# Kernel optimization log

Hardware: AMD Instinct MI355X
Metric: run time of the kernel (lower is better)

Reference implementation:

```python
"""Hybrid bidirectional encoder layer (Hymba-style parallel head groups).

One combined input projection feeds two token mixers that read the same
RMS-normalised input: (A) a multi-scale centred pooling mixer (PoolFormer
style, 4 channel groups, windows 2/4/8/16) and (B) bidirectional differential
attention (Diff-Transformer style, QK-norm + rotary). Their outputs are
concatenated and mixed by one output projection. A gated MLP with a centred
width-3 depthwise convolution between the up-projection and the activation
is the channel mixer. The same weights serve two request batches.

Inputs:  x_prompt (BATCH, SEQ, D_MODEL), x_sample (DEC_BATCH, DEC_SEQ, D_MODEL)
Outputs: (y_prompt (BATCH, SEQ, D_MODEL), y_sample (DEC_BATCH, DEC_SEQ, D_MODEL))
"""
import math
import jax, jax.numpy as jnp
from jax import lax

D_MODEL = 1024
BATCH = 16
SEQ = 4096
DEPTH = 1
DEC_BATCH = 8
DEC_SEQ = 8192

N_HEADS = 4
HEAD_DIM = 64
V_DIM = 2 * HEAD_DIM
ATTN_WIDTH = N_HEADS * V_DIM
QK_WIDTH = N_HEADS * 2 * HEAD_DIM
POOL_WINDOWS = (2, 4, 8, 16)
N_POOL_GROUPS = len(POOL_WINDOWS)
POOL_GROUP_DIM = 128
POOL_WIDTH = N_POOL_GROUPS * POOL_GROUP_DIM
MIX_WIDTH = ATTN_WIDTH + POOL_WIDTH
IN_WIDTH = 2 * QK_WIDTH + ATTN_WIDTH + POOL_WIDTH
D_FF = 2816
CONV_WIDTH = 3
ROPE_THETA = 10000.0
Q_BLOCK = 128
EPS = 1e-6


def rms_norm(x, g):
    xf = x.astype(jnp.float32)
    y = xf * lax.rsqrt(jnp.mean(xf * xf, axis=-1, keepdims=True) + EPS)
    return (y * g.astype(jnp.float32)).astype(x.dtype)


def rope_tables(seq_len, dtype):
    inv = ROPE_THETA ** (-jnp.arange(0, HEAD_DIM, 2, dtype=jnp.float32) / HEAD_DIM)
    ang = jnp.arange(seq_len, dtype=jnp.float32)[:, None] * inv[None, :]
    ang = jnp.concatenate([ang, ang], axis=-1)
    return jnp.cos(ang).astype(dtype), jnp.sin(ang).astype(dtype)


def apply_rope(x, cos, sin):
    c = cos[None, :, None, None, :]
    s = sin[None, :, None, None, :]
    x1, x2 = jnp.split(x, 2, axis=-1)
    return x * c + jnp.concatenate([-x2, x1], axis=-1) * s


def diff_attention(q, k, v, lam):
    B, S = q.shape[0], q.shape[1]
    nb = S // Q_BLOCK
    scale = 1.0 / math.sqrt(HEAD_DIM)
    qb = jnp.moveaxis(q.reshape(B, nb, Q_BLOCK, N_HEADS, 2, HEAD_DIM), 1, 0)

    def one_block(qblk):
        s = jnp.einsum('bqhmd,bkhmd->bhmqk', qblk, k).astype(jnp.float32) * scale
        p = jax.nn.softmax(s, axis=-1)
        a = p[:, :, 0] - lam * p[:, :, 1]
        return jnp.einsum('bhqk,bkhe->bqhe', a.astype(v.dtype), v)

    o = lax.map(one_block, qb)
    return jnp.moveaxis(o, 0, 1).reshape(B, S, N_HEADS, V_DIM)


def multiscale_pool(p):
    B, S = p.shape[0], p.shape[1]
    pf = p.astype(jnp.float32)
    cs = jnp.concatenate([jnp.zeros((B, 1) + pf.shape[2:], jnp.float32),
                          jnp.cumsum(pf, axis=1)], axis=1)
    idx = jnp.arange(S)
    outs = []
    for g, w in enumerate(POOL_WINDOWS):
        lo = jnp.maximum(idx - w // 2, 0)
        hi = jnp.minimum(idx + w // 2 - 1, S - 1)
        csg = cs[:, :, g]
        tot = csg[:, hi + 1] - csg[:, lo]
        cnt = (hi - lo + 1).astype(jnp.float32)[None, :, None]
        outs.append(tot / cnt - pf[:, :, g])
    return jnp.stack(outs, axis=2).astype(p.dtype)


def depthwise_conv_centred(h, w, b):
    hp = jnp.pad(h, ((0, 0), (1, 1), (0, 0)))
    S = h.shape[1]
    return hp[:, 0:S] * w[0] + hp[:, 1:S + 1] * w[1] + hp[:, 2:S + 2] * w[2] + b


def encoder_layer(x, layer_idx, norm1_g, w_in, q_norm_g, k_norm_g, lambda_q1,
                  lambda_k1, lambda_q2, lambda_k2, subln_g, w_pool, pool_scale,
                  w_out, norm2_g, w_up, conv_w, conv_b, w_down):
    B, S, _ = x.shape
    lambda_init = 0.8 - 0.6 * math.exp(-0.3 * layer_idx)
    h = rms_norm(x, norm1_g)
    z = jnp.einsum('bsd,de->bse', h, w_in)
    zq, zk, zv, zp = jnp.split(
        z, [QK_WIDTH, 2 * QK_WIDTH, 2 * QK_WIDTH + ATTN_WIDTH], axis=-1)
    q = rms_norm(zq.reshape(B, S, N_HEADS, 2, HEAD_DIM), q_norm_g)
    k = rms_norm(zk.reshape(B, S, N_HEADS, 2, HEAD_DIM), k_norm_g)
    cos, sin = rope_tables(S, x.dtype)
    q = apply_rope(q, cos, sin)
    k = apply_rope(k, cos, sin)
    v = zv.reshape(B, S, N_HEADS, V_DIM)
    lam = (jnp.exp(jnp.sum(lambda_q1.astype(jnp.float32) * lambda_k1.astype(jnp.float32)))
           - jnp.exp(jnp.sum(lambda_q2.astype(jnp.float32) * lambda_k2.astype(jnp.float32)))
           + lambda_init)
    o = diff_attention(q, k, v, lam)
    o = rms_norm(o, subln_g) * (1.0 - lambda_init)
    o_attn = o.reshape(B, S, ATTN_WIDTH)
    pg = multiscale_pool(zp.reshape(B, S, N_POOL_GROUPS, POOL_GROUP_DIM))
    pg = jnp.einsum('bsgc,gce->bsge', pg, w_pool).reshape(B, S, POOL_WIDTH)
    o_pool = pg * pool_scale
    mixed = jnp.concatenate([o_attn, o_pool], axis=-1)
    x = x + jnp.einsum('bse,ed->bsd', mixed, w_out)
    h2 = rms_norm(x, norm2_g)
    u = jnp.einsum('bsd,df->bsf', h2, w_up)
    u = depthwise_conv_centred(u, conv_w, conv_b)
    gate, val = jnp.split(u, 2, axis=-1)
    x = x + jnp.einsum('bsf,fd->bsd', jax.nn.silu(gate) * val, w_down)
    return x


def setup_inputs(seed: int = 0) -> dict:
    key = jax.random.key(seed)
    ks = jax.random.split(key, 20)
    n = lambda k, shape, s: jax.random.normal(k, shape, jnp.float32) * s
    L = DEPTH
    return {
        "x_prompt": n(ks[0], (BATCH, SEQ, D_MODEL), 1.0),
        "x_sample": n(ks[1], (DEC_BATCH, DEC_SEQ, D_MODEL), 1.0),
        "norm1_g": 1.0 + n(ks[2], (L, D_MODEL), 0.02),
        "w_in": n(ks[3], (L, D_MODEL, IN_WIDTH), D_MODEL ** -0.5),
        "q_norm_g": 1.0 + n(ks[4], (L, HEAD_DIM), 0.02),
        "k_norm_g": 1.0 + n(ks[5], (L, HEAD_DIM), 0.02),
        "lambda_q1": n(ks[6], (L, HEAD_DIM), 0.1),
        "lambda_k1": n(ks[7], (L, HEAD_DIM), 0.1),
        "lambda_q2": n(ks[8], (L, HEAD_DIM), 0.1),
        "lambda_k2": n(ks[9], (L, HEAD_DIM), 0.1),
        "subln_g": 1.0 + n(ks[10], (L, V_DIM), 0.02),
        "w_pool": n(ks[11], (L, N_POOL_GROUPS, POOL_GROUP_DIM, POOL_GROUP_DIM), POOL_GROUP_DIM ** -0.5),
        "pool_scale": 1.0 + n(ks[12], (L, POOL_WIDTH), 0.1),
        "w_out": n(ks[13], (L, MIX_WIDTH, D_MODEL), MIX_WIDTH ** -0.5),
        "norm2_g": 1.0 + n(ks[14], (L, D_MODEL), 0.02),
        "w_up": n(ks[15], (L, D_MODEL, 2 * D_FF), D_MODEL ** -0.5),
        "conv_w": n(ks[16], (L, CONV_WIDTH, 2 * D_FF), CONV_WIDTH ** -0.5),
        "conv_b": n(ks[17], (L, 2 * D_FF), 0.01),
        "w_down": n(ks[18], (L, D_FF, D_MODEL), D_FF ** -0.5),
    }


def reference(x_prompt, x_sample, norm1_g, w_in, q_norm_g, k_norm_g, lambda_q1,
              lambda_k1, lambda_q2, lambda_k2, subln_g, w_pool, pool_scale,
              w_out, norm2_g, w_up, conv_w, conv_b, w_down):
    yp = x_prompt
    ys = x_sample
    for l in range(DEPTH):
        params = (norm1_g[l], w_in[l], q_norm_g[l], k_norm_g[l], lambda_q1[l],
                  lambda_k1[l], lambda_q2[l], lambda_k2[l], subln_g[l], w_pool[l],
                  pool_scale[l], w_out[l], norm2_g[l], w_up[l], conv_w[l],
                  conv_b[l], w_down[l])
        yp = encoder_layer(yp, l, *params)
        ys = encoder_layer(ys, l, *params)
    return (yp, ys)
```

## Files before the change

### kernel.hip

```cpp
#include <hip/hip_runtime.h>
#include <hip/hip_cooperative_groups.h>
#include <cstdio>
#include <cstdint>
namespace cg = cooperative_groups;

namespace pg8 {
#define PG8_LAS __attribute__((address_space(3)))
typedef unsigned short bf16_t;
typedef short bf16x8 __attribute__((ext_vector_type(8)));
typedef float f32x4 __attribute__((ext_vector_type(4)));
typedef unsigned u32x4 __attribute__((ext_vector_type(4)));
constexpr int BM = 256, BK = 64, HALF = 128, HTB = HALF * BK * 2  , STAGE_BYTES = 8 * HTB, NXCD = 8, WGM = 8;

__host__ __device__ __forceinline__ int lds_byte(int r, int c) { const int st = (r >> 4) * 2 + (c >> 5), rr = r & 15, cc = c & 31, ob = rr * 64 + cc * 2; return st * 1024 + (ob ^ (((ob >> 9) & 1) << 5)); }
__host__ __device__ __forceinline__ void stage_rc(int b, int& R, int& C) { const int st = b / 1024, sb = b % 1024, swz = sb ^ (((sb >> 9) & 1) << 5); R = (st >> 1) * 16 + swz / 64; C = (st & 1) * 32 + (swz % 64) / 2; }
__host__ __device__ __forceinline__ int perm32(int rho) { const int n = rho >> 4, i = rho & 15; return 8 * (i >> 2) + 4 * n + (i & 3); }

struct Unit { int pm, pn; };
struct Gemm { const bf16_t* A; const bf16_t* Bt; int M, N, K; };

struct StaticOrder {
    int nM, nN, nwg, G, c; int halo;
    __host__ __device__ void init_tiles(int nM_, int nN_, int G_, int c_, int halo_) { nM = nM_; nN = nN_; nwg = nM * nN; G = G_; c = c_; halo = halo_; }
    __device__ __forceinline__ long a_off(int pm, int K) const { return halo ? ((long)254 * pm - 1) * (long)K * 2 : (long)pm * 256 * (long)K * 2; }
// ... 59 lines not shown
    } else {
        PG8_STAGE(PG8_SB(0, 0), cB, voffB); PG8_STAGE(PG8_SA(0, 0), cA, voffA); PG8_STAGE(PG8_SB(0, 1), cB + hstep, voffB); PG8_STAGE(PG8_SA(0, 1), cA + hstep, voffA);
        if (wr == 1) PG8_BAR;
        PG8_WAIT_V(4); PG8_BAR;
        PG8_STAGE(PG8_SB(1, 0), cB + kstep, voffB); PG8_STAGE(PG8_SA(1, 0), cA + kstep, voffA); PG8_STAGE(PG8_SB(1, 1), cB + hstep + kstep, voffB);
        PG8_WAIT_V(6); PG8_BAR;
    }
    for (;;) {
        const bool has_next = S.next(ui + 1, nxt);
        const char* nA = has_next ? (const char*)g.A + S.a_off(nxt.pm, K) : cA; const char* nB = has_next ? (const char*)g.Bt + (size_t)nxt.pn * tstep : cB;
        for (int t = 0; t < nt; t += 2) {
            const bool last = (t == nt - 2);
            const char* a1 = cA + (size_t)(t + 1) * kstep;
            const char* a2 = last ? nA : cA + (size_t)(t + 2) * kstep; const char* b2 = last ? nB : cB + (size_t)(t + 2) * kstep;
            const char* a3 = a2 + kstep; const char* b3 = b2 + kstep;
            if (last && has_next) S.a_ready(nxt);
            if constexpr (SP2) {
            PG8_LDB(B0, 0, 0); PG8_LDB(B1, 0, 1); PG8_SCHED; PG8_LDA(At, 0, 0); PG8_STAGE(PG8_SA(1, 1), a1 + hstep, voffA);
            PG8_WAIT_V(8); PG8_WAIT_L(0); PG8_BAR; PG8_MMA(0, 0, At, B0); PG8_MMA(0, 1, At, B1); PG8_BAR; PG8_SCHED;
            PG8_LDA(At, 0, 1); PG8_STAGE(PG8_SB(0, 0), b2, voffB); PG8_STAGE(PG8_SB(0, 1), b2 + hstep, voffB); PG8_STAGE(PG8_SA(0, 0), a2, voffA);
            PG8_WAIT_V(8); PG8_WAIT_L(0); PG8_BAR; PG8_MMA(1, 0, At, B0); PG8_MMA(1, 1, At, B1); PG8_BAR; PG8_SCHED;
            PG8_LDB(B0, 1, 0); PG8_LDB(B1, 1, 1); PG8_SCHED; PG8_LDA(At, 1, 0); PG8_STAGE(PG8_SA(0, 1), a2 + hstep, voffA);
            PG8_WAIT_V(8); PG8_WAIT_L(0); PG8_BAR; PG8_MMA(0, 0, At, B0); PG8_MMA(0, 1, At, B1); PG8_BAR; PG8_SCHED;
            PG8_LDA(At, 1, 1); PG8_STAGE(PG8_SB(1, 0), b3, voffB); PG8_STAGE(PG8_SB(1, 1), b3 + hstep, voffB); PG8_STAGE(PG8_SA(1, 0), a3, voffA);
            PG8_WAIT_V(8); PG8_WAIT_L(0); PG8_BAR; PG8_MMA(1, 0, At, B0); PG8_MMA(1, 1, At, B1); PG8_BAR; PG8_SCHED;
            } else {
            PG8_LDB(B0, 0, 0); PG8_SCHED; PG8_LDA(At, 0, 0); PG8_STAGE(PG8_SA(1, 1), a1 + hstep, voffA);
            PG8_WAIT_L(8); PG8_BAR; PG8_WAIT_L(0); PG8_MMA(0, 0, At, B0); PG8_BAR; PG8_SCHED;
            PG8_LDB(B1, 0, 1); PG8_STAGE(PG8_SB(0, 0), b2, voffB);
            PG8_BAR; PG8_WAIT_L(0); PG8_MMA(0, 1, At, B1); PG8_BAR;
            PG8_LDA(At, 0, 1); PG8_STAGE(PG8_SA(0, 0), a2, voffA);
            PG8_BAR; PG8_WAIT_L(0); PG8_MMA(1, 0, At, B0); PG8_BAR; PG8_SCHED;
            PG8_STAGE(PG8_SB(0, 1), b2 + hstep, voffB);
            PG8_WAIT_V(6); PG8_BAR; PG8_MMA(1, 1, At, B1); PG8_BAR;
            PG8_LDB(B0, 1, 0); PG8_SCHED; PG8_LDA(At, 1, 0); PG8_STAGE(PG8_SA(0, 1), a2 + hstep, voffA);
            PG8_WAIT_L(8); PG8_BAR; PG8_WAIT_L(0); PG8_MMA(0, 0, At, B0); PG8_BAR; PG8_SCHED;
            PG8_LDB(B1, 1, 1); PG8_STAGE(PG8_SB(1, 0), b3, voffB);
            PG8_BAR; PG8_WAIT_L(0); PG8_MMA(0, 1, At, B1); PG8_BAR;
            PG8_LDA(At, 1, 1); PG8_STAGE(PG8_SA(1, 0), a3, voffA);
            PG8_BAR; PG8_WAIT_L(0); PG8_MMA(1, 0, At, B0); PG8_BAR; PG8_SCHED;
            PG8_STAGE(PG8_SB(1, 1), b3 + hstep, voffB);
            PG8_WAIT_V(6); PG8_BAR; PG8_MMA(1, 1, At, B1); PG8_BAR;
            }
        }
        if constexpr (ALIGN_EPI) { if (wr == 0) PG8_BAR; }
        if constexpr (!Epi::AFTER_DRAIN) { E(acc, cur, wr, wc, fr, fq); S.done(cur); }
        if (!has_next) break;
#pragma unroll
        for (int a = 0; a < 2; ++a)
#pragma unroll
            for (int b = 0; b < 2; ++b)
#pragma unroll
                for (int m = 0; m < 4; ++m)
#pragma unroll
                    for (int n = 0; n < 2; ++n) acc[a][b][m][n] = (f32x4){0.f, 0.f, 0.f, 0.f};
        cur = nxt; cA = nA; cB = nB; ++ui;
        if constexpr (ALIGN_EPI) { if (wr == 1) PG8_BAR; }
    }
    PG8_WAIT_V(0);
    if constexpr (!ALIGN_EPI) { if (wr == 0) PG8_BAR; }
    PG8_BAR;
    if constexpr (Epi::AFTER_DRAIN) { E.fused(acc, cur, wr, wc, fr, fq, lds, wid, lane); S.done(cur); }
#undef PG8_SA
#undef PG8_SB
#undef PG8_STAGE
#undef PG8_LDA
#undef PG8_LDB
#undef PG8_MMA
#undef PG8_WAIT_V
#undef PG8_WAIT_L
#undef PG8_BAR
#undef PG8_SCHED
}
}

using pg8::bf16_t; using pg8::bf16x8; using pg8::f32x4; using pg8::u32x4; using pg8::Unit; using pg8::cvt_pk_bf16;
#define LAS __attribute__((address_space(3)))
typedef float f32x16 __attribute__((ext_vector_type(16)));
typedef unsigned u32x2 __attribute__((ext_vector_type(2)));
constexpr int DM = 1024, MTOK = 131072, NPROMPT = 65536, SEQP = 4096, SEQS = 8192, DFF = 2816;
constexpr float EPSV = 1e-6f;
constexpr float QSCALE = 0.125f * 1.4426950408889634f;
constexpr size_t MiB = 1024 * 1024;
constexpr size_t WS_WQKP = 0, WS_WV = 3 * MiB, WS_WOUT = 4 * MiB, WS_WUP = 6 * MiB, WS_WDN = 17 * MiB, WS_COS = 23 * MiB, WS_SIN = 24 * MiB, WS_RSS = 25 * MiB, WS_QKG = 25 * MiB + 768 * 1024,
                 WS_XB = 26 * MiB, WS_Q = WS_XB, WS_K = WS_XB + 128 * MiB, WS_ACT = 282 * MiB, WS_VT = WS_ACT, WS_ZP = WS_ACT + 128 * MiB, WS_H = WS_ACT + 256 * MiB,
                 WS_END = WS_ACT + 704 * MiB;
constexpr int LDS_STAGE = 131072, LDS_EDGE = 8192, LDS_TOTAL = 147456;

struct Params {
    const float* in[19];
    float* out;
    unsigned char* ws;
};
enum { I_XP = 0, I_XS, I_N1G, I_WIN, I_QG, I_KG, I_LQ1, I_LK1, I_LQ2, I_LK2, I_SUBG, I_WPOOL, I_PSCALE, I_WOUT, I_N2G, I_WUP, I_CONVW, I_CONVB, I_WDOWN };

__device__ __forceinline__ int lane_id() { int l; asm volatile("v_mbcnt_lo_u32_b32 %0, -1, 0\n\tv_mbcnt_hi_u32_b32 %0, -1, %0" : "=v"(l)); return l; }
__device__ __forceinline__ bf16_t f2bf(float x) { unsigned u = __float_as_uint(x); u += 0x7fffu + ((u >> 16) & 1u); return (bf16_t)(u >> 16); }
__device__ __forceinline__ float bf2f(unsigned short b) { return __uint_as_float(((unsigned)b) << 16); }
__device__ __forceinline__ float bflo(unsigned w) { return __uint_as_float(w << 16); }
__device__ __forceinline__ float bfhi(unsigned w) { return __uint_as_float(w & 0xffff0000u); }
__device__ __forceinline__ u32x4 pack8(f32x4 a, f32x4 b) { u32x4 w; w.x = cvt_pk_bf16(a[0], a[1]); w.y = cvt_pk_bf16(a[2], a[3]); w.z = cvt_pk_bf16(b[0], b[1]); w.w = cvt_pk_bf16(b[2], b[3]); return w; }
__device__ __forceinline__ u32x2 pack4(f32x4 a) { u32x2 w; w.x = cvt_pk_bf16(a[0], a[1]); w.y = cvt_pk_bf16(a[2], a[3]); return w; }

struct EpiQKP {
    static constexpr bool PERM = true, AFTER_DRAIN = false;
    unsigned char* ws; const float *qkg  , *cosT, *sinT;
    __device__ __forceinline__ void operator()(f32x4 (&acc)[2][2][4][2], const Unit& u, int wr, int wc, int fr, int fq) const {
        const int kind = u.pn >> 1;
        bf16_t* base = (bf16_t*)(ws + (kind == 0 ? WS_Q : (kind == 1 ? WS_K : WS_ZP)));
        const int colbase = (u.pn & 1) * 256 + wc * 64, i0 = 8 * fq;
        if (kind < 2) {
            const float* g = qkg + kind * 64;
            const float osc = kind == 0 ? QSCALE : 1.0f;
            const f32x4 g00 = *(const f32x4*)(g + i0), g01 = *(const f32x4*)(g + i0 + 4), g10 = *(const f32x4*)(g + 32 + i0), g11 = *(const f32x4*)(g + 32 + i0 + 4);
#pragma unroll
            for (int ai = 0; ai < 2; ++ai)
#pragma unroll
                for (int m = 0; m < 4; ++m) {
                    const int row = u.pm * 256 + ai * 128 + wr * 64 + m * 16 + fr;
                    const int pos = row < NPROMPT ? (row & (SEQP - 1)) : (row & (SEQS - 1));
                    const f32x4 a00 = acc[ai][0][m][0], a01 = acc[ai][0][m][1], a10 = acc[ai][1][m][0], a11 = acc[ai][1][m][1];
                    f32x4 sq = a00 * a00 + a01 * a01 + a10 * a10 + a11 * a11;
                    float ss = (sq[0] + sq[1]) + (sq[2] + sq[3]);
                    ss += __shfl_xor(ss, 16); ss += __shfl_xor(ss, 32);
                    const float rstd = rsqrtf(ss * (1.0f / 64.0f) + EPSV) * osc;
                    const f32x4 cs0 = *(const f32x4*)(cosT + pos * 32 + i0), sn0 = *(const f32x4*)(sinT + pos * 32 + i0);
                    const f32x4 cs1 = *(const f32x4*)(cosT + pos * 32 + i0 + 4), sn1 = *(const f32x4*)(sinT + pos * 32 + i0 + 4);
                    const f32x4 y00 = a00 * rstd * g00, y01 = a01 * rstd * g01, y10 = a10 * rstd * g10, y11 = a11 * rstd * g11;
                    bf16_t* rp = base + (size_t)row * 512 + colbase + i0;
                    *(u32x4*)(rp) = pack8(y00 * cs0 - y10 * sn0, y01 * cs1 - y11 * sn1);
                    *(u32x4*)(rp + 32) = pack8(y10 * cs0 + y00 * sn0, y11 * cs1 + y01 * sn1);
                    asm volatile("" ::: "memory");
                }
        } else {
#pragma unroll
            for (int ai = 0; ai < 2; ++ai)
#pragma unroll
                for (int m = 0; m < 4; ++m) {
                    const int row = u.pm * 256 + ai * 128 + wr * 64 + m * 16 + fr;
                    bf16_t* rp = base + (size_t)row * 512 + colbase + i0;
#pragma unroll
                    for (int bj = 0; bj < 2; ++bj) *(u32x4*)(rp + 32 * bj) = pack8(acc[ai][bj][m][0], acc[ai][bj][m][1]);
                }
        }
    }
};
struct EpiVT {
    static constexpr bool PERM = true, AFTER_DRAIN = false;
    bf16_t* vT;
    __device__ __forceinline__ void operator()(f32x4 (&acc)[2][2][4][2], const Unit& u, int wr, int wc, int fr, int fq) const {
#pragma unroll
        for (int ai = 0; ai < 2; ++ai)
#pragma unroll
            for (int m = 0; m < 4; ++m) {
                const int row = u.pm * 256 + ai * 128 + wr * 64 + m * 16 + fr;
                bf16_t* rp = vT + (size_t)row * MTOK + (size_t)u.pn * 256 + wc * 32 + 16 * (fq >> 1) + 4 * (fq & 1);
#pragma unroll
                for (int bj = 0; bj < 2; ++bj)
#pragma unroll
                    for (int n = 0; n < 2; ++n) *(u32x2*)(rp + 128 * bj + 8 * n) = pack4(acc[ai][bj][m][n]);
            }
    }
};
struct EpiRes1 {
    static constexpr bool PERM = true, AFTER_DRAIN = false;
    const float *xp, *xs; bf16_t* xb; float* rss;
    __device__ __forceinline__ void operator()(f32x4 (&acc)[2][2][4][2], const Unit& u, int wr, int wc, int fr, int fq) const {
// ... 58 lines not shown
                f32x4 pe[2], ne[2];
#pragma unroll
                for (int bj = 0; bj < 2; ++bj) {
                    pe[bj] = blk > 0 ? *(const LAS f32x4*)(edge + ((blk - 1) * 2 + 1) * 256 + 128 * bj + pcol + 4 * n) : (f32x4){0.f, 0.f, 0.f, 0.f};
                    ne[bj] = blk < 3 ? *(const LAS f32x4*)(edge + ((blk + 1) * 2 + 0) * 256 + 128 * bj + pcol + 4 * n) : (f32x4){0.f, 0.f, 0.f, 0.f};
                }
#pragma unroll
                for (int m = 0; m < 4; ++m) {
                    const int r = ai * 128 + wr * 64 + m * 16 + fr, tok = tok0 + r;
                    bool isfirst = false, islast = false;
                    if (BND) { const int S1 = (tok < NPROMPT ? SEQP : SEQS) - 1, pos = tok & S1; isfirst = pos == 0; islast = pos == S1; }
                    f32x4 cv[2];
#pragma unroll
                    for (int bj = 0; bj < 2; ++bj) {
                        const f32x4 cur = acc[ai][bj][m][n];
                        const f32x4 ups = m > 0 ? acc[ai][bj][m > 0 ? m - 1 : 0][n] : pe[bj];
                        const f32x4 dns = m < 3 ? acc[ai][bj][m < 3 ? m + 1 : 3][n] : ne[bj];
                        f32x4 prev, next;
#pragma unroll
                        for (int j = 0; j < 4; ++j) {
                            const float t1 = fr == 15 ? ups[j] : cur[j]; float pv = dpp_ror1(t1);
                            const float t2 = fr == 0 ? dns[j] : cur[j]; float nx = dpp_ror15(t2);
                            if (BND) { prev[j] = isfirst ? 0.f : pv; next[j] = islast ? 0.f : nx; } else { prev[j] = pv; next[j] = nx; }
                        }
                        cv[bj] = w0[bj] * prev + w1[bj] * cur + w2[bj] * next + bb[bj];
                    }
                    f32x4 a;
#pragma unroll
                    for (int j = 0; j < 4; ++j) { const float g = cv[0][j]; const float sg = __builtin_amdgcn_rcpf(1.0f + __builtin_amdgcn_exp2f(-1.4426950408889634f * g)); a[j] = g * sg * cv[1][j]; }
                    if (r >= 1 && r <= 254 && (!BND || tok < MTOK)) *(u32x2*)(act + (size_t)tok * DFF + fcol + 4 * n) = pack4(a);
                    asm volatile("" ::: "memory");
                }
            }
        }
    }
    __device__ __forceinline__ void operator()(f32x4 (&acc)[2][2][4][2], const Unit& u, int wr, int wc, int fr, int fq) const {
        asm volatile("" : "+v"(fr), "+v"(fq));
        const int tok0 = 254 * u.pm - 1;
        const int pcol = wc * 32 + 8 * fq;
        const bool bnd = (tok0 < 0) || (((tok0 & (SEQP - 1)) + 256) >= SEQP) || (tok0 + 256 > MTOK);
#pragma unroll
        for (int ai = 0; ai < 2; ++ai)
#pragma unroll
            for (int m = 0; m < 4; ++m) {
                const int tok = tok0 + ai * 128 + wr * 64 + m * 16 + fr;
                if (bnd) {
                    const bool valid = (tok >= 0) && (tok < MTOK);
                    float rs = 0.f; if (valid) rs = rsqrtf(rss[tok] * (1.0f / 1024.0f) + EPSV);
#pragma unroll
                    for (int bj = 0; bj < 2; ++bj)
#pragma unroll
                        for (int n = 0; n < 2; ++n) { f32x4 x = acc[ai][bj][m][n] * rs;
#pragma unroll
                            for (int j = 0; j < 4; ++j) x[j] = valid ? x[j] : 0.f;
                            acc[ai][bj][m][n] = x; }
                } else {
                    const float rs = rsqrtf(rss[tok] * (1.0f / 1024.0f) + EPSV);
#pragma unroll
                    for (int bj = 0; bj < 2; ++bj)
#pragma unroll
                        for (int n = 0; n < 2; ++n) acc[ai][bj][m][n] = acc[ai][bj][m][n] * rs;
                }
            }
#pragma unroll
        for (int ai = 0; ai < 2; ++ai) {
            const int blk = 2 * ai + wr;
            if (fr == 0) {
#pragma unroll
                for (int bj = 0; bj < 2; ++bj)
#pragma unroll
                    for (int n = 0; n < 2; ++n) *(LAS f32x4*)(edge + (blk * 2 + 0) * 256 + 128 * bj + pcol + 4 * n) = acc[ai][bj][0][n];
            }
            if (fr == 15) {
#pragma unroll
                for (int bj = 0; bj < 2; ++bj)
#pragma unroll
                    for (int n = 0; n < 2; ++n) *(LAS f32x4*)(edge + (blk * 2 + 1) * 256 + 128 * bj + pcol + 4 * n) = acc[ai][bj][3][n];
            }
        }
        asm volatile("s_waitcnt lgkmcnt(0)\n\ts_barrier" ::: "memory");
        if (bnd) conv_gate<true>(acc, u, wr, wc, fr, fq, tok0, pcol); else conv_gate<false>(acc, u, wr, wc, fr, fq, tok0, pcol);
    }
};

__device__ __forceinline__ void p0_prologue(const Params& p, LAS unsigned char* lds, const int wave_s) {
    int tid_ = wave_s * 64 + lane_id(); asm volatile("" : "+v"(tid_));
    const int tid = tid_, G = gridDim.x, gt = blockIdx.x * 512 + tid, GT = G * 512, lane = tid & 63, wid = tid >> 6;
    unsigned char* ws = p.ws;
    bf16_t* WQKP = (bf16_t*)(ws + WS_WQKP); bf16_t* WV = (bf16_t*)(ws + WS_WV); bf16_t* WOUT = (bf16_t*)(ws + WS_WOUT); bf16_t* WUP = (bf16_t*)(ws + WS_WUP); bf16_t* WDN = (bf16_t*)(ws + WS_WDN);
    LAS float* tile = (LAS float*)lds;
    for (int t = blockIdx.x; t < 2752; t += G) {
        const float* src; int ld, k0, n0, kind;
        if (t < 512) { kind = 0; k0 = (t >> 5) * 64; n0 = (t & 31) * 64; src = p.in[I_WIN]; ld = 2048; }
        else if (t < 640) { const int u = t - 512; kind = 1; k0 = (u >> 4) * 64; n0 = (u & 15) * 64; src = p.in[I_WOUT]; ld = 1024; }
        else if (t < 2048) { const int u = t - 640; kind = 2; k0 = (u / 88) * 64; n0 = (u % 88) * 64; src = p.in[I_WUP]; ld = 5632; }
        else { const int u = t - 2048; kind = 3; k0 = (u >> 4) * 64; n0 = (u & 15) * 64; src = p.in[I_WDOWN]; ld = 1024; }
#pragma unroll
        for (int i = 0; i < 8; ++i) { const int e = tid + i * 512, kk = e >> 6, nn = e & 63;
            float v = src[(size_t)(k0 + kk) * ld + n0 + nn];
            if (kind == 1) v *= p.in[I_SUBG][(k0 + kk) & 127] * 0.8f;
            if (kind == 2) v *= p.in[I_N2G][k0 + kk];
            tile[kk * 65 + nn] = v; }
        __syncthreads();
#pragma unroll
        for (int i = 0; i < 8; ++i) { const int e = tid + i * 512, nn = e >> 6, kk = e & 63, n = n0 + nn; bf16_t* dst;
            if (kind == 0) {
                if (n < 1024 || n >= 1536) { const int L = n < 1024 ? n : n - 512; const int prow = (L & ~255) + ((L >> 5) & 1) * 128 + ((L >> 6) & 3) * 32 + (L & 31); dst = WQKP + (size_t)prow * 1024 + k0 + kk; }
                else dst = WV + (size_t)(n - 1024) * 1024 + k0 + kk;
            } else if (kind == 1) dst = WOUT + (size_t)n * 1024 + k0 + kk;
            else if (kind == 2) { const int f = n < DFF ? n : n - DFF; const int prow = (f >> 7) * 256 + (n < DFF ? 0 : 128) + (f & 127); dst = WUP + (size_t)prow * 1024 + k0 + kk; }
            else dst = WDN + (size_t)n * DFF + k0 + kk;
            *dst = f2bf(tile[kk * 65 + nn]); }
        __syncthreads();
    }
    for (int o = gt; o < 128 * 1024; o += GT) {
        const int n = o & 1023, c = o >> 10;
        const float* wo = p.in[I_WOUT] + (size_t)512 * 1024 + n;
        float a0 = 0.f, a1 = 0.f, a2 = 0.f, a3 = 0.f;
        const float* wp = p.in[I_WPOOL] + (size_t)c * 128; const float* ps = p.in[I_PSCALE];
#pragma unroll 8
        for (int e = 0; e < 128; ++e) {
            a0 += wp[e] * ps[e] * wo[(size_t)e * 1024];
            a1 += wp[16384 + e] * ps[128 + e] * wo[(size_t)(128 + e) * 1024];
            a2 += wp[32768 + e] * ps[256 + e] * wo[(size_t)(256 + e) * 1024];
            a3 += wp[49152 + e] * ps[384 + e] * wo[(size_t)(384 + e) * 1024];
        }
        bf16_t* dst = WOUT + (size_t)n * 1024 + 512 + c;
        dst[0] = f2bf(a0); dst[128] = f2bf(a1); dst[256] = f2bf(a2); dst[384] = f2bf(a3);
    }
    float* cosT = (float*)(ws + WS_COS); float* sinT = (float*)(ws + WS_SIN);
    for (int o = gt; o < 8192 * 32; o += GT) {
        const int s = o >> 5, i = o & 31;
        const float inv = exp2f(-(float)i * (13.287712379549449f / 32.0f));
        const float ang = (float)s * inv;
        const double rev = (double)ang * 0.15915494309189535; const float fr = (float)(rev - __builtin_rint(rev));
        cosT[o] = __builtin_amdgcn_cosf(fr); sinT[o] = __builtin_amdgcn_sinf(fr);
    }
    float* rss = (float*)(ws + WS_RSS);
    for (int o = gt; o < MTOK; o += GT) rss[o] = 0.f;
    if (gt < 128) ((float*)(ws + WS_QKG))[gt] = gt < 64 ? p.in[I_QG][gt] : p.in[I_KG][gt - 64];
    bf16_t* H = (bf16_t*)(ws + WS_H);
    f32x4 g1[4];
#pragma unroll
    for (int i = 0; i < 4; ++i) g1[i] = *(const f32x4*)(p.in[I_N1G] + lane * 4 + 256 * i);
    for (int row = blockIdx.x * 8 + wid; row < MTOK; row += G * 8) {
        const float* xr = (row < NPROMPT ? p.in[I_XP] + (size_t)row * DM : p.in[I_XS] + (size_t)(row - NPROMPT) * DM) + lane * 4;
        f32x4 v[4]; float ss = 0.f;
#pragma unroll
        for (int i = 0; i < 4; ++i) { v[i] = *(const f32x4*)(xr + 256 * i); ss += (v[i][0] * v[i][0] + v[i][1] * v[i][1]) + (v[i][2] * v[i][2] + v[i][3] * v[i][3]); }
#pragma unroll
        for (int o = 1; o < 64; o <<= 1) ss += __shfl_xor(ss, o);
        const float rstd = rsqrtf(ss * (1.0f / 1024.0f) + EPSV);
        bf16_t* hr = H + (size_t)row * DM + lane * 4;
#pragma unroll
        for (int i = 0; i < 4; ++i) *(u32x2*)(hr + 256 * i) = pack4(v[i] * rstd * g1[i]);
    }
}

__device__ __forceinline__ void pool_phase(const bf16_t* zp, bf16_t* mixed, const int wave_s) {
    const int lane = lane_id(), c0 = lane * 8, half = 1 << (lane >> 4);
    for (int r = blockIdx.x * 8 + wave_s; r < MTOK / 64; r += gridDim.x * 8) {
        const int tok_base = r * 64, S = tok_base < NPROMPT ? SEQP : SEQS, pos0 = tok_base & (S - 1);
        const bf16_t* zs = zp + (size_t)(tok_base - pos0) * 512 + c0;
        bf16_t* ms = mixed + (size_t)(tok_base - pos0) * DM + 512 + c0;
        float s0 = 0.f, s1 = 0.f, s2 = 0.f, s3 = 0.f, s4 = 0.f, s5 = 0.f, s6 = 0.f, s7 = 0.f;
#define POOL_ACC(V_, sg) do { s0 += sg bflo(V_.x); s1 += sg bfhi(V_.x); s2 += sg bflo(V_.y); s3 += sg bfhi(V_.y); s4 += sg bflo(V_.z); s5 += sg bfhi(V_.z); s6 += sg bflo(V_.w); s7 += sg bfhi(V_.w); } while (0)
// ... 179 lines not shown
            const int r32 = ln & 31, hi = ln >> 5, kx = r32 & 15, vx = (r32 >> 1) & 7;
            if (t + 1 < NT) {
                unsigned koff[2], voff[2];
#pragma unroll
                for (int i = 0; i < 2; ++i) {
                    const int kr = 4 * (2 * wid + i) + (ln >> 4), kc = (ln & 15) ^ (kr & 15); koff[i] = (unsigned)(kr * 512 + kc * 8) * 2u;
                    const int vd = 8 * (2 * wid + i) + (ln >> 3), vc = (ln & 7) ^ ((vd >> 1) & 7); voff[i] = (unsigned)(vd * MTOK + vc * 8) * 2u;
                }
                ATT_DMA(nb, Kg + (size_t)(t + 1) * 64 * 512, Vg + (t + 1) * 64);
            }
            const LAS unsigned char* Qs = lds + 2 * ABUF + wid * (32 * QROW) + r32 * QROW + hi * 16;
            int kxh = (kx >> 1) << 5, vxh = (vx >> 1) << 5, kq = cb + r32 * KROW + ((hi ^ (kx & 1)) << 4), vq = cb + KBUF + r32 * VROW + ((hi ^ (vx & 1)) << 4);
            asm volatile("" : "+v"(kxh), "+v"(vxh), "+v"(kq), "+v"(vq));
            const LAS unsigned char* Kb = lds + kq;
            const LAS unsigned char* Vb = lds + vq;
#pragma unroll
            for (int m = 0; m < 2; ++m) {
                f32x16 s0, s1;
#pragma unroll
                for (int i = 0; i < 16; ++i) { s0[i] = 0.f; s1[i] = 0.f; }
#pragma unroll
                for (int d0 = 0; d0 < 4; ++d0) {
                    const int kpos = ((m * 4 + d0) << 5) ^ kxh;
                    const bf16x8 k0 = *(const LAS bf16x8*)(Kb + kpos), k1 = *(const LAS bf16x8*)(Kb + 32 * KROW + kpos);
                    const bf16x8 qv = *(const LAS bf16x8*)(Qs + m * 128 + d0 * 32);
                    s0 = MFMA32(k0, qv, s0); s1 = MFMA32(k1, qv, s1);
                    if (d0 == 1) __builtin_amdgcn_sched_barrier(0);
                }
                __builtin_amdgcn_sched_barrier(0);
                float ls = 0.f, ls2 = 0.f;
#pragma unroll
                for (int i = 0; i < 16; ++i) { float e0 = __builtin_amdgcn_exp2f(s0[i]), e1 = __builtin_amdgcn_exp2f(s1[i]); asm volatile("" : "+v"(e0), "+v"(e1)); s0[i] = e0; s1[i] = e1; ls += e0; ls2 += e1; }
                ls += ls2;
                l[m] += ls;
                const bf16x8 p0 = packp(s0, 0), p1 = packp(s0, 1), p2 = packp(s1, 0), p3 = packp(s1, 1);
                __builtin_amdgcn_sched_barrier(0);
#pragma unroll
                for (int db = 0; db < 4; ++db) {
                    const LAS unsigned char* vb = Vb + db * 32 * VROW;
                    const bf16x8 v0 = *(const LAS bf16x8*)(vb + (0 ^ vxh)), v1 = *(const LAS bf16x8*)(vb + (32 ^ vxh)), v2 = *(const LAS bf16x8*)(vb + (64 ^ vxh)), v3 = *(const LAS bf16x8*)(vb + (96 ^ vxh));
                    o[m][db] = MFMA32(v0, p0, o[m][db]); o[m][db] = MFMA32(v1, p1, o[m][db]); o[m][db] = MFMA32(v2, p2, o[m][db]); o[m][db] = MFMA32(v3, p3, o[m][db]);
                    if (db == 1) __builtin_amdgcn_sched_barrier(0);
                }
                __builtin_amdgcn_sched_barrier(0);
            }
            asm volatile("s_waitcnt vmcnt(0)" ::: "memory");
            __syncthreads();
        }
        const float l0 = l[0] + __shfl_xor(l[0], 32), l1 = l[1] + __shfl_xor(l[1], 32);
        const float c0 = 1.0f / l0, c1 = lam / l1;
        float ss = 0.f;
#pragma unroll
        for (int db = 0; db < 4; ++db)
#pragma unroll
            for (int i = 0; i < 16; ++i) { const float v = o[0][db][i] * c0 - o[1][db][i] * c1; o[0][db][i] = v; ss += v * v; }
        ss += __shfl_xor(ss, 32);
        const float rstd = rsqrtf(ss * (1.0f / 128.0f) + EPSV);
        int lane2 = lane_id(); asm volatile("" : "+v"(lane2));
        bf16_t* orow = mixed + ((size_t)tok0 + qb * 256 + wid * 32 + (lane2 & 31)) * DM + h * 128 + 4 * (lane2 >> 5);
#pragma unroll
        for (int db = 0; db < 4; ++db)
#pragma unroll
            for (int i4 = 0; i4 < 4; ++i4) {
                u32x2 w; w.x = cvt_pk_bf16(o[0][db][4 * i4] * rstd, o[0][db][4 * i4 + 1] * rstd); w.y = cvt_pk_bf16(o[0][db][4 * i4 + 2] * rstd, o[0][db][4 * i4 + 3] * rstd);
                *(u32x2*)(orow + 32 * db + 8 * i4) = w;
            }
    }
    __builtin_amdgcn_s_setprio(0);
}


__global__ void __launch_bounds__(512) fwd_megakernel(Params p) {
    extern __shared__ __attribute__((aligned(16))) unsigned char lds_raw[];
    LAS unsigned char* lds = (LAS unsigned char*)lds_raw;
    cg::grid_group grid = cg::this_grid();
    unsigned char* ws = p.ws;
    const int G = gridDim.x, c = blockIdx.x;
    const int wave_s = __builtin_amdgcn_readfirstlane((int)threadIdx.x >> 6);
    bf16_t* WQKP = (bf16_t*)(ws + WS_WQKP); bf16_t* WV = (bf16_t*)(ws + WS_WV); bf16_t* WOUT = (bf16_t*)(ws + WS_WOUT); bf16_t* WUP = (bf16_t*)(ws + WS_WUP); bf16_t* WDN = (bf16_t*)(ws + WS_WDN);
    float* cosT = (float*)(ws + WS_COS); float* sinT = (float*)(ws + WS_SIN); float* rss = (float*)(ws + WS_RSS);
    bf16_t* Q = (bf16_t*)(ws + WS_Q); bf16_t* Kt = (bf16_t*)(ws + WS_K); bf16_t* VT = (bf16_t*)(ws + WS_VT); bf16_t* ZP = (bf16_t*)(ws + WS_ZP);
    bf16_t* H = (bf16_t*)(ws + WS_H); bf16_t* MIX = H; bf16_t* XB = (bf16_t*)(ws + WS_XB); bf16_t* ACT = (bf16_t*)(ws + WS_ACT);

#ifndef SKIP_P0
    p0_prologue(p, lds, wave_s);
#endif
    grid.sync();
#ifndef SKIP_P1
    {
        pg8::Gemm g{H, WQKP, MTOK, 1536, DM}; pg8::StaticOrder S; S.init(MTOK, 1536, G, c);
        EpiQKP E{ws, (const float*)(ws + WS_QKG), cosT, sinT};
        pg8::gemm_phase<EpiQKP, pg8::StaticOrder, true, true>(lds, g, S, E, wave_s);
    }
    {
        pg8::Gemm g{WV, H, 512, MTOK, DM}; pg8::StaticOrder S; S.init(512, MTOK, G, c);
        EpiVT E{VT};
        pg8::gemm_phase<EpiVT, pg8::StaticOrder, true, true>(lds, g, S, E, wave_s);
    }
#endif
    grid.sync();
#ifndef SKIP_P2
    pool_phase(ZP, MIX, wave_s);
    {
        float d1 = 0.f, d2 = 0.f;
        for (int i = 0; i < 64; ++i) { d1 += p.in[I_LQ1][i] * p.in[I_LK1][i]; d2 += p.in[I_LQ2][i] * p.in[I_LK2][i]; }
        const float lam = __builtin_bit_cast(float, __builtin_amdgcn_readfirstlane(__builtin_bit_cast(int, __expf(d1) - __expf(d2) + 0.2f)));
        float gq = 0.f, gk = 0.f;
        for (int i = 0; i < 64; ++i) { gq = fmaxf(gq, fabsf(p.in[I_QG][i])); gk = fmaxf(gk, fabsf(p.in[I_KG][i])); }
        const float bound = 64.0f * QSCALE * gq * gk;
        if (bound < 100.0f) attn_phase_fast(lds, Q, Kt, VT, MIX, lam, wave_s);
        else attn_phase_online(lds, Q, Kt, VT, MIX, lam, wave_s);
    }
#endif
    grid.sync();
#ifndef SKIP_P3
    {
        pg8::Gemm g{MIX, WOUT, MTOK, DM, DM}; pg8::StaticOrder S; S.init(MTOK, DM, G, c);
        EpiRes1 E{p.in[I_XP], p.in[I_XS], XB, rss};
        pg8::gemm_phase<EpiRes1, pg8::StaticOrder, true, true>(lds, g, S, E, wave_s);
    }
#endif
    grid.sync();
#ifndef SKIP_P4
    {
        pg8::Gemm g{XB, WUP, MTOK, 2 * DFF, DM}; pg8::StaticOrder S; S.init_tiles(517, 22, G, c, 1);
        EpiConvGate E{rss, p.in[I_CONVW], p.in[I_CONVB], ACT, (LAS float*)(lds + LDS_STAGE)};
        pg8::gemm_phase<EpiConvGate, pg8::StaticOrder, true, true>(lds, g, S, E, wave_s);
    }
#endif
    grid.sync();
#ifndef SKIP_P5
    {
        pg8::Gemm g{ACT, WDN, MTOK, DM, DFF}; pg8::StaticOrder S; S.init(MTOK, DM, G, c);
        EpiRes2 E{XB, p.out};
        pg8::gemm_phase<EpiRes2, pg8::StaticOrder, true, true>(lds, g, S, E, wave_s);
    }
#endif
}

extern "C" void kernel_launch(void* const* d_in, const int* in_sizes, int n_in, void* d_out, int out_size, void* d_ws, size_t ws_size, hipStream_t stream) {
    static int grid_blocks = 0;
    if (grid_blocks == 0) {
        if (n_in != 19 || ws_size < WS_END) { fprintf(stderr, "kernel_launch: unexpected n_in %d / ws_size %zu (need %zu)\n", n_in, ws_size, (size_t)WS_END); grid_blocks = -1; return; }
        int dev = 0, cus = 0, per_cu = 0;
        (void)hipGetDevice(&dev);
        (void)hipDeviceGetAttribute(&cus, hipDeviceAttributeMultiprocessorCount, dev);
        if (hipFuncSetAttribute((const void*)fwd_megakernel, hipFuncAttributeMaxDynamicSharedMemorySize, LDS_TOTAL) != hipSuccess) { fprintf(stderr, "kernel_launch: hipFuncSetAttribute failed\n"); grid_blocks = -1; return; }
        if (hipOccupancyMaxActiveBlocksPerMultiprocessor(&per_cu, (const void*)fwd_megakernel, 512, LDS_TOTAL) != hipSuccess || per_cu < 1) { fprintf(stderr, "kernel_launch: occupancy query failed (%d)\n", per_cu); (void)hipGetLastError(); per_cu = 1; }
        grid_blocks = cus * per_cu;
    }
    if (grid_blocks < 0) return;
    Params p{};
    for (int i = 0; i < 19; ++i) p.in[i] = (const float*)d_in[i];
    p.out = (float*)d_out; p.ws = (unsigned char*)d_ws;
    void* args[] = {&p};
    hipError_t e = hipLaunchCooperativeKernel((const void*)fwd_megakernel, dim3(grid_blocks), dim3(512), args, LDS_TOTAL, stream);
    if (e != hipSuccess) fprintf(stderr, "cooperative launch failed: %s (grid %d)\n", hipGetErrorString(e), grid_blocks);
}
```

Measured before the change: 6.573 ms.

## Replace later grid syncs with hierarchical per-XCD atomic barrier

Adds a two-level barrier that first gathers blocks within each XCD on a per-XCD counter, then has one leader per XCD meet on a top-level counter, and uses it in place of four of the cooperative grid.sync calls. The aim is to cut cross-die atomic traffic and barrier latency between the megakernel phases. It costs a hipMemsetAsync of the barrier words before every launch, and adds spin timeouts that could break out early and so risk correctness. Memory ordering now rests on explicit agent-scope fences.

New measurement: 6.524 ms. No clear change (-0.7%).

```diff
diff --git a/kernel.hip b/kernel.hip
--- a/kernel.hip
+++ b/kernel.hip
@@ -165,7 +165,7 @@
 constexpr float EPSV = 1e-6f;
 constexpr float QSCALE = 0.125f * 1.4426950408889634f;
 constexpr size_t MiB = 1024 * 1024;
-constexpr size_t WS_WQKP = 0, WS_WV = 3 * MiB, WS_WOUT = 4 * MiB, WS_WUP = 6 * MiB, WS_WDN = 17 * MiB, WS_COS = 23 * MiB, WS_SIN = 24 * MiB, WS_RSS = 25 * MiB, WS_QKG = 25 * MiB + 768 * 1024,
+constexpr size_t WS_WQKP = 0, WS_WV = 3 * MiB, WS_WOUT = 4 * MiB, WS_WUP = 6 * MiB, WS_WDN = 17 * MiB, WS_COS = 23 * MiB, WS_SIN = 24 * MiB, WS_RSS = 25 * MiB, WS_QKG = 25 * MiB + 768 * 1024, WS_BAR = 25 * MiB + 832 * 1024,
                  WS_XB = 26 * MiB, WS_Q = WS_XB, WS_K = WS_XB + 128 * MiB, WS_ACT = 282 * MiB, WS_VT = WS_ACT, WS_ZP = WS_ACT + 128 * MiB, WS_H = WS_ACT + 256 * MiB,
                  WS_END = WS_ACT + 704 * MiB;
 constexpr int LDS_STAGE = 131072, LDS_EDGE = 8192, LDS_TOTAL = 147456;
@@ -390,6 +390,74 @@
         if (bnd) conv_gate<true>(acc, u, wr, wc, fr, fq, tok0, pcol); else conv_gate<false>(acc, u, wr, wc, fr, fq, tok0, pcol);
     }
 };
+
+#define XB_TMO      128
+#define XB_XCNT(j)  (256  + 64 * (j))
+#define XB_XSUB(j)  (1280 + 64 * (j))
+#define XB_XGEN(j)  (2304 + 64 * (j))
+#define XB_TOP      3328
+#define XB_TOPGEN   3392
+#define XCD_BAR_WORDS 3456
+#define XB_SPIN_CAP (1u << 18)
+
+__device__ __forceinline__ unsigned xb_ld(unsigned* p)              { return __hip_atomic_load(p, __ATOMIC_RELAXED, __HIP_MEMORY_SCOPE_AGENT); }
+__device__ __forceinline__ unsigned xb_add(unsigned* p, unsigned v) { return __hip_atomic_fetch_add(p, v, __ATOMIC_RELAXED, __HIP_MEMORY_SCOPE_AGENT); }
+__device__ __forceinline__ unsigned xb_xcc_id() { return (unsigned)__builtin_amdgcn_s_getreg((3 << 11) | 20) & 0xFu; }
+#define XB_SPIN(cond, bar) do { unsigned _sp = 0; while (cond) { __builtin_amdgcn_s_sleep(1); \
+    if ((++_sp & 255u) == 0u) { if (xb_ld(&(bar)[XB_TMO])) break; if (_sp > XB_SPIN_CAP) { atomicAdd(&(bar)[XB_TMO], 1u); break; } } } } while (0)
+
+struct XcdBarrier {
+    unsigned* bar; unsigned x;
+    volatile LAS unsigned* st;
+};
+
+__device__ __forceinline__ XcdBarrier xcd_barrier_post(unsigned* bar, volatile LAS unsigned* st) {
+    XcdBarrier b; b.bar = bar; b.x = xb_xcc_id(); b.st = st;
+    if (threadIdx.x == 0) (void)xb_add(&bar[XB_XCNT(b.x)], 1u);
+    return b;
+}
+__device__ __forceinline__ void xcd_barrier_complete(unsigned* bar, unsigned x, unsigned& nloc, unsigned& nx) {
+    const unsigned G = gridDim.x * gridDim.y * gridDim.z;
+    unsigned sum, cnt, mine, sp = 0u;
+    for (;;) {
+        sum = 0u; cnt = 0u; mine = 0u;
+#pragma unroll
+        for (unsigned j = 0; j < 16; ++j) { const unsigned c = xb_ld(&bar[XB_XCNT(j)]); sum += c; cnt += (c > 0u) ? 1u : 0u; mine = (j == x) ? c : mine; }
+        if (sum == G) break;
+        __builtin_amdgcn_s_sleep(1);
+        if ((++sp & 255u) == 0u) { if (xb_ld(&bar[XB_TMO])) break; if (sp > XB_SPIN_CAP) { atomicAdd(&bar[XB_TMO], 1u); break; } }
+    }
+    nloc = mine > 0u ? mine : 1u; nx = cnt > 0u ? cnt : 1u;
+}
+
+__device__ __forceinline__ void xcd_barrier(const XcdBarrier& b) {
+    asm volatile("s_waitcnt vmcnt(0)" ::: "memory");
+    __syncthreads();
+    if (threadIdx.x == 0) {
+        unsigned* bar = b.bar;
+        __builtin_amdgcn_s_waitcnt(0);
+        unsigned nloc = b.st[0], nx = b.st[1];
+        if (nloc == 0u) { xcd_barrier_complete(bar, b.x, nloc, nx); b.st[0] = nloc; b.st[1] = nx; }
+        const unsigned old = xb_add(&bar[XB_XSUB(b.x)], 1u);
+        const unsigned gen = old / nloc;
+        if (old + 1u == (gen + 1u) * nloc) {
+            __builtin_amdgcn_fence(__ATOMIC_RELEASE, "agent");
+            asm volatile("s_waitcnt vmcnt(0)" ::: "memory");
+            const unsigned og = xb_add(&bar[XB_TOP], 1u);
+            const unsigned tg = og / nx;
+            if (og + 1u == (tg + 1u) * nx) xb_add(&bar[XB_TOPGEN], 1u);
+            else XB_SPIN(xb_ld(&bar[XB_TOPGEN]) == tg, bar);
+            __builtin_amdgcn_fence(__ATOMIC_ACQUIRE, "agent");
+            xb_add(&bar[XB_XGEN(b.x)], 1u);
+            asm volatile("s_waitcnt vmcnt(0)" ::: "memory");
+        } else {
+            XB_SPIN(xb_ld(&bar[XB_XGEN(b.x)]) == gen, bar);
+            __builtin_amdgcn_fence(__ATOMIC_ACQUIRE, "agent");
+            asm volatile("s_waitcnt vmcnt(0)" ::: "memory");
+        }
+    }
+    __syncthreads();
+}
 
 __device__ __forceinline__ void p0_prologue(const Params& p, LAS unsigned char* lds, const int wave_s) {
     int tid_ = wave_s * 64 + lane_id(); asm volatile("" : "+v"(tid_));
@@ -735,6 +803,10 @@
     bf16_t* Q = (bf16_t*)(ws + WS_Q); bf16_t* Kt = (bf16_t*)(ws + WS_K); bf16_t* VT = (bf16_t*)(ws + WS_VT); bf16_t* ZP = (bf16_t*)(ws + WS_ZP);
     bf16_t* H = (bf16_t*)(ws + WS_H); bf16_t* MIX = H; bf16_t* XB = (bf16_t*)(ws + WS_XB); bf16_t* ACT = (bf16_t*)(ws + WS_ACT);
 
+    volatile LAS unsigned* xb_st = (volatile LAS unsigned*)(lds + LDS_STAGE + LDS_EDGE);
+    if (threadIdx.x < 4) xb_st[threadIdx.x] = 0u;
+    __syncthreads();
+    const XcdBarrier xbar = xcd_barrier_post((unsigned*)(ws + WS_BAR), xb_st);
 #ifndef SKIP_P0
     p0_prologue(p, lds, wave_s);
 #endif
@@ -751,7 +823,7 @@
         pg8::gemm_phase<EpiVT, pg8::StaticOrder, true, true>(lds, g, S, E, wave_s);
     }
 #endif
-    grid.sync();
+    xcd_barrier(xbar);
 #ifndef SKIP_P2
     pool_phase(ZP, MIX, wave_s);
     {
@@ -765,7 +837,7 @@
         else attn_phase_online(lds, Q, Kt, VT, MIX, lam, wave_s);
     }
 #endif
-    grid.sync();
+    xcd_barrier(xbar);
 #ifndef SKIP_P3
     {
         pg8::Gemm g{MIX, WOUT, MTOK, DM, DM}; pg8::StaticOrder S; S.init(MTOK, DM, G, c);
@@ -773,7 +845,7 @@
         pg8::gemm_phase<EpiRes1, pg8::StaticOrder, true, true>(lds, g, S, E, wave_s);
     }
 #endif
-    grid.sync();
+    xcd_barrier(xbar);
 #ifndef SKIP_P4
     {
         pg8::Gemm g{XB, WUP, MTOK, 2 * DFF, DM}; pg8::StaticOrder S; S.init_tiles(517, 22, G, c, 1);
@@ -781,7 +853,7 @@
         pg8::gemm_phase<EpiConvGate, pg8::StaticOrder, true, true>(lds, g, S, E, wave_s);
     }
 #endif
-    grid.sync();
+    xcd_barrier(xbar);
 #ifndef SKIP_P5
     {
         pg8::Gemm g{ACT, WDN, MTOK, DM, DFF}; pg8::StaticOrder S; S.init(MTOK, DM, G, c);
@@ -803,6 +875,7 @@
         grid_blocks = cus * per_cu;
     }
     if (grid_blocks < 0) return;
+    if (hipMemsetAsync((char*)d_ws + WS_BAR, 0, XCD_BAR_WORDS * sizeof(unsigned), stream) != hipSuccess) { fprintf(stderr, "kernel_launch: hipMemsetAsync of the barrier words failed\n"); return; }
     Params p{};
     for (int i = 0; i < 19; ++i) p.in[i] = (const float*)d_in[i];
     p.out = (float*)d_out; p.ws = (unsigned char*)d_ws;
```
